# Performance work log

Measured on AMD Instinct MI355X. Metric: run time of the kernel, lower is better.

## Reference

```python
"""Hybrid macaron decoder layer with parallel head groups (Hymba-style integration).

Per layer (pre-RMSNorm everywhere, residual stream shared by all sub-layers):
  x = x + 1/2 * SwiGLU_1(RMSNorm(x))                          # macaron half-step FFN (before mixing)
  h = RMSNorm(x)
  z = h @ W_in   (one combined projection; columns partitioned among head groups)
     -> [u_A | v_A]                 : chunked causal spatial-gating MLP groups (mixer A)
     -> [c_q | c_kv | k_rope]        : multi-head latent attention groups (mixer B)
  y = concat(RMSNorm_g(A(u_A, v_A)), RMSNorm_h(B(c_q, c_kv, k_rope))) @ W_out
  x = x + y
  x = x + 1/2 * SwiGLU_2(RMSNorm(x))                          # macaron half-step FFN (after mixing)

Inputs:  x (BATCH, SEQ, D_MODEL) float32, positions (BATCH, SEQ) int32, per-layer weights
         stacked along a leading DEPTH axis.
Output:  (BATCH, SEQ, D_MODEL) float32.
"""
import jax, jax.numpy as jnp
from jax import lax

D_MODEL = 2048
BATCH = 16
SEQ = 2048
DEPTH = 1

MIX_WIDTH = D_MODEL
GMLP_WIDTH = MIX_WIDTH // 2
GMLP_GROUP_DIM = 128
GMLP_GROUPS = GMLP_WIDTH // GMLP_GROUP_DIM
GMLP_CHUNK = 128
V_HEAD_DIM = 128
MLA_HEADS = (MIX_WIDTH - GMLP_WIDTH) // V_HEAD_DIM
QK_NOPE_DIM = 128
QK_ROPE_DIM = 64
QK_HEAD_DIM = QK_NOPE_DIM + QK_ROPE_DIM
Q_LORA_RANK = 512
KV_LORA_RANK = 512
ROPE_THETA = 10000.0
ATTN_BLOCK = 128
IN_COLS = 2 * GMLP_WIDTH + Q_LORA_RANK + KV_LORA_RANK + QK_ROPE_DIM
D_FF = 5504
EPS = 1e-6


def rmsnorm(x, g):
    """RMS normalisation over the last axis, statistics in float32."""
    x32 = x.astype(jnp.float32)
    y = x32 * lax.rsqrt(jnp.mean(x32 * x32, axis=-1, keepdims=True) + EPS)
    return (y * g.astype(jnp.float32)).astype(x.dtype)


def swiglu(x, w_gate, w_up, w_down):
    return (jax.nn.silu(x @ w_gate) * (x @ w_up)) @ w_down


def rope_tables(positions):
    """positions (B,S) int32 -> cos, sin of shape (B,S,1,QK_ROPE_DIM//2), float32."""
    half = QK_ROPE_DIM // 2
    inv_freq = 1.0 / (ROPE_THETA ** (jnp.arange(half, dtype=jnp.float32) / half))
    ang = positions.astype(jnp.float32)[..., None] * inv_freq
    return jnp.cos(ang)[:, :, None, :], jnp.sin(ang)[:, :, None, :]


def apply_rope(x, cos, sin):
    """Half-split rotary on x (B,S,H,QK_ROPE_DIM)."""
    x1, x2 = jnp.split(x.astype(jnp.float32), 2, axis=-1)
    return jnp.concatenate([x1 * cos - x2 * sin, x2 * cos + x1 * sin], axis=-1).astype(x.dtype)


def gmlp_mixer(z, v_norm_g, w_s, b_s):
    """Chunked causal spatial gating: u * (tril(W_s) v + b) inside each 128-position chunk.
    z: (B,S,2*GMLP_WIDTH); w_s: (G,T,T); b_s: (G,T). Returns (B,S,GMLP_WIDTH)."""
    B, S, _ = z.shape
    z = jax.nn.gelu(z, approximate=False)
    u, v = jnp.split(z, 2, axis=-1)
    v = rmsnorm(v, v_norm_g)
    n_chunks = S // GMLP_CHUNK
    v = v.reshape(B, n_chunks, GMLP_CHUNK, GMLP_GROUPS, GMLP_GROUP_DIM)
    w_causal = jnp.tril(w_s)
    mixed = jnp.einsum('gts,bcsgd->bctgd', w_causal, v) + b_s.T[None, None, :, :, None]
    return u * mixed.reshape(B, S, GMLP_WIDTH)


def mla_mixer(c_q, c_kv, k_rope, cos, sin, q_norm_g, w_q_up, kv_norm_g, w_kv_up,
              q_head_g, k_head_g):
    """Multi-head latent attention with decoupled rotary key and per-head QK RMS-norm.
    c_q (B,S,Q_LORA_RANK), c_kv (B,S,KV_LORA_RANK), k_rope (B,S,QK_ROPE_DIM).
    Returns (B,S,MLA_HEADS,V_HEAD_DIM)."""
    B, S, _ = c_q.shape
    q = (rmsnorm(c_q, q_norm_g) @ w_q_up).reshape(B, S, MLA_HEADS, QK_HEAD_DIM)
    kv = (rmsnorm(c_kv, kv_norm_g) @ w_kv_up).reshape(B, S, MLA_HEADS, QK_NOPE_DIM + V_HEAD_DIM)
    k_nope, v = jnp.split(kv, [QK_NOPE_DIM], axis=-1)
    k_r = jnp.broadcast_to(k_rope[:, :, None, :], (B, S, MLA_HEADS, QK_ROPE_DIM))
    k = jnp.concatenate([k_nope, k_r], axis=-1)
    q = rmsnorm(q, q_head_g)
    k = rmsnorm(k, k_head_g)
    q = jnp.concatenate([q[..., :QK_NOPE_DIM], apply_rope(q[..., QK_NOPE_DIM:], cos, sin)], axis=-1)
    k = jnp.concatenate([k[..., :QK_NOPE_DIM], apply_rope(k[..., QK_NOPE_DIM:], cos, sin)], axis=-1)
    scale = QK_HEAD_DIM ** -0.5
    outs = []
    for i in range(S // ATTN_BLOCK):
        q_blk = q[:, i * ATTN_BLOCK:(i + 1) * ATTN_BLOCK]
        kv_len = (i + 1) * ATTN_BLOCK
        s = jnp.einsum('bqhd,bkhd->bhqk', q_blk, k[:, :kv_len]).astype(jnp.float32) * scale
        q_pos = i * ATTN_BLOCK + jnp.arange(ATTN_BLOCK)
        mask = q_pos[:, None] >= jnp.arange(kv_len)[None, :]
        s = jnp.where(mask[None, None], s, jnp.float32(-1e30))
        p = jax.nn.softmax(s, axis=-1).astype(v.dtype)
        outs.append(jnp.einsum('bhqk,bkhd->bqhd', p, v[:, :kv_len]))
    return jnp.concatenate(outs, axis=1)


def setup_inputs(seed: int = 0) -> dict:
    key = jax.random.key(seed)
    ks = jax.random.split(key, 32)
    f32 = jnp.float32

    def normal(k, shape, scale):
        return jax.random.normal(k, shape, f32) * scale

    def gain(k, shape):
        return 1.0 + 0.05 * jax.random.normal(k, shape, f32)

    L = DEPTH
    x = jax.random.normal(ks[0], (BATCH, SEQ, D_MODEL), f32)
    offsets = jax.random.randint(ks[1], (BATCH, 1), 0, 4096, dtype=jnp.int32)
    positions = (offsets + jnp.arange(SEQ, dtype=jnp.int32)[None, :]).astype(jnp.int32)
    return {
        "x": x,
        "positions": positions,
        "ffn1_norm_g": gain(ks[2], (L, D_MODEL)),
        "ffn1_w_gate": normal(ks[3], (L, D_MODEL, D_FF), D_MODEL ** -0.5),
        "ffn1_w_up": normal(ks[4], (L, D_MODEL, D_FF), D_MODEL ** -0.5),
        "ffn1_w_down": normal(ks[5], (L, D_FF, D_MODEL), D_FF ** -0.5),
        "mix_norm_g": gain(ks[6], (L, D_MODEL)),
        "w_in": normal(ks[7], (L, D_MODEL, IN_COLS), D_MODEL ** -0.5),
        "gmlp_v_norm_g": gain(ks[8], (L, GMLP_WIDTH)),
        "gmlp_w_s": normal(ks[9], (L, GMLP_GROUPS, GMLP_CHUNK, GMLP_CHUNK), 0.5 * GMLP_CHUNK ** -0.5),
        "gmlp_b_s": 1.0 + 0.1 * jax.random.normal(ks[10], (L, GMLP_GROUPS, GMLP_CHUNK), f32),
        "mla_q_norm_g": gain(ks[11], (L, Q_LORA_RANK)),
        "mla_w_q_up": normal(ks[12], (L, Q_LORA_RANK, MLA_HEADS * QK_HEAD_DIM), Q_LORA_RANK ** -0.5),
        "mla_kv_norm_g": gain(ks[13], (L, KV_LORA_RANK)),
        "mla_w_kv_up": normal(ks[14], (L, KV_LORA_RANK, MLA_HEADS * (QK_NOPE_DIM + V_HEAD_DIM)), KV_LORA_RANK ** -0.5),
        "mla_q_head_g": gain(ks[15], (L, QK_HEAD_DIM)),
        "mla_k_head_g": gain(ks[16], (L, QK_HEAD_DIM)),
        "gmlp_out_g": gain(ks[17], (L, GMLP_GROUPS, GMLP_GROUP_DIM)),
        "mla_out_g": gain(ks[18], (L, MLA_HEADS, V_HEAD_DIM)),
        "w_out": normal(ks[19], (L, MIX_WIDTH, D_MODEL), MIX_WIDTH ** -0.5),
        "ffn2_norm_g": gain(ks[20], (L, D_MODEL)),
        "ffn2_w_gate": normal(ks[21], (L, D_MODEL, D_FF), D_MODEL ** -0.5),
        "ffn2_w_up": normal(ks[22], (L, D_MODEL, D_FF), D_MODEL ** -0.5),
        "ffn2_w_down": normal(ks[23], (L, D_FF, D_MODEL), D_FF ** -0.5),
    }


def reference(x, positions, ffn1_norm_g, ffn1_w_gate, ffn1_w_up, ffn1_w_down, mix_norm_g, w_in,
              gmlp_v_norm_g, gmlp_w_s, gmlp_b_s, mla_q_norm_g, mla_w_q_up, mla_kv_norm_g,
              mla_w_kv_up, mla_q_head_g, mla_k_head_g, gmlp_out_g, mla_out_g, w_out,
              ffn2_norm_g, ffn2_w_gate, ffn2_w_up, ffn2_w_down):
    B, S, _ = x.shape
    cos, sin = rope_tables(positions)
    split_pts = [2 * GMLP_WIDTH, 2 * GMLP_WIDTH + Q_LORA_RANK,
                 2 * GMLP_WIDTH + Q_LORA_RANK + KV_LORA_RANK]
    for l in range(DEPTH):
        x = x + 0.5 * swiglu(rmsnorm(x, ffn1_norm_g[l]), ffn1_w_gate[l], ffn1_w_up[l], ffn1_w_down[l])
        h = rmsnorm(x, mix_norm_g[l])
        z = h @ w_in[l]
        z_a, c_q, c_kv, k_rope = jnp.split(z, split_pts, axis=-1)
        y_a = gmlp_mixer(z_a, gmlp_v_norm_g[l], gmlp_w_s[l], gmlp_b_s[l])
        y_a = rmsnorm(y_a.reshape(B, S, GMLP_GROUPS, GMLP_GROUP_DIM), gmlp_out_g[l])
        y_b = mla_mixer(c_q, c_kv, k_rope, cos, sin, mla_q_norm_g[l], mla_w_q_up[l],
                        mla_kv_norm_g[l], mla_w_kv_up[l], mla_q_head_g[l], mla_k_head_g[l])
        y_b = rmsnorm(y_b, mla_out_g[l])
        y = jnp.concatenate([y_a.reshape(B, S, GMLP_WIDTH), y_b.reshape(B, S, MLA_HEADS * V_HEAD_DIM)], axis=-1)
        x = x + y @ w_out[l]
        x = x + 0.5 * swiglu(rmsnorm(x, ffn2_norm_g[l]), ffn2_w_gate[l], ffn2_w_up[l], ffn2_w_down[l])
    return x
```

## Files before the change

kernel.hip:

```cpp
#include <hip/hip_runtime.h>
#include <hip/hip_cooperative_groups.h>
#include <cstdio>
#include <cstdint>
#include <cstddef>
namespace cg = cooperative_groups;

#ifndef MK_MULTI
#define MK_MULTI 0
#endif

constexpr int BATCH = 16, SEQ = 2048, DM = 2048, MTOK = BATCH * SEQ, DFF = 5504, NGU = 2 * DFF;
constexpr int ZLD = 3328;
constexpr int NH = 8, QKD = 192, VD = 128, QW = NH * QKD  ;
constexpr float EPS = 1e-6f;

namespace pg8 {
#define PG8_LAS __attribute__((address_space(3)))
typedef unsigned short bf16_t;
typedef short bf16x8 __attribute__((ext_vector_type(8)));
typedef float f32x4 __attribute__((ext_vector_type(4)));
typedef float f32x2 __attribute__((ext_vector_type(2)));
typedef unsigned u32x4 __attribute__((ext_vector_type(4)));
typedef unsigned u32x2 __attribute__((ext_vector_type(2)));
typedef __bf16 bf16x2_t __attribute__((ext_vector_type(2)));
// ... 125 lines not shown
#define PG8_SCHED __builtin_amdgcn_sched_barrier(0)
    Unit cur, nxt; int ui = 0;
    if (!S.next(0, cur)) return;
    f32x4 acc[2][2][4][2];
#pragma unroll
    for (int a = 0; a < 2; ++a)
#pragma unroll
        for (int b = 0; b < 2; ++b)
#pragma unroll
            for (int m = 0; m < 4; ++m)
#pragma unroll
                for (int n = 0; n < 2; ++n) acc[a][b][m][n] = (f32x4){0.f, 0.f, 0.f, 0.f};
    bf16x8 At[4][2], B0[2][2], B1[2][2];
    const char* cA = (const char*)g.A + (size_t)cur.pm * tstepA; const char* cB = (const char*)g.Bt + (size_t)cur.pn * tstepB;
    PG8_STAGE(PG8_SB(0, 0), cB, voffB); PG8_STAGE(PG8_SB(0, 1), cB + hstepB, voffB); PG8_STAGE(PG8_SA(0, 0), cA, voffA); PG8_STAGE(PG8_SA(0, 1), cA + hstepA, voffA);
    if (wr == 1) PG8_BAR;
    PG8_WAIT_V(2); PG8_BAR;
    PG8_STAGE(PG8_SB(1, 0), cB + kstep, voffB); PG8_STAGE(PG8_SA(1, 0), cA + kstep, voffA); PG8_STAGE(PG8_SB(1, 1), cB + hstepB + kstep, voffB);
    PG8_WAIT_V(6); PG8_BAR;
    for (;;) {
        const bool has_next = S.next(ui + 1, nxt);
        const char* nA = has_next ? (const char*)g.A + (size_t)nxt.pm * tstepA : cA; const char* nB = has_next ? (const char*)g.Bt + (size_t)nxt.pn * tstepB : cB;
        for (int t = 0; t < nt; t += 2) {
            const bool last = (t == nt - 2);
            const char* a1 = cA + (size_t)(t + 1) * kstep;
            const char* a2 = last ? nA : cA + (size_t)(t + 2) * kstep; const char* b2 = last ? nB : cB + (size_t)(t + 2) * kstep;
            const char* a3 = a2 + kstep; const char* b3 = b2 + kstep;
            PG8_LDB(B0, 0, 0); PG8_LDB(B1, 0, 1); PG8_SCHED; PG8_LDA(At, 0, 0); PG8_STAGE(PG8_SA(1, 1), a1 + hstepA, voffA);
            PG8_WAIT_V(8); PG8_WAIT_L(0); PG8_BAR; PG8_MMA(0, 0, At, B0); PG8_MMA(0, 1, At, B1); PG8_BAR; PG8_SCHED;
            PG8_LDA(At, 0, 1); PG8_STAGE(PG8_SB(0, 0), b2, voffB); PG8_STAGE(PG8_SB(0, 1), b2 + hstepB, voffB); PG8_STAGE(PG8_SA(0, 0), a2, voffA);
            PG8_WAIT_V(8); PG8_WAIT_L(0); PG8_BAR; PG8_MMA(1, 0, At, B0); PG8_MMA(1, 1, At, B1); PG8_BAR; PG8_SCHED;
            PG8_LDB(B0, 1, 0); PG8_LDB(B1, 1, 1); PG8_SCHED; PG8_LDA(At, 1, 0); PG8_STAGE(PG8_SA(0, 1), a2 + hstepA, voffA);
            PG8_WAIT_V(8); PG8_WAIT_L(0); PG8_BAR; PG8_MMA(0, 0, At, B0); PG8_MMA(0, 1, At, B1); PG8_BAR; PG8_SCHED;
            PG8_LDA(At, 1, 1); PG8_STAGE(PG8_SB(1, 0), b3, voffB); PG8_STAGE(PG8_SB(1, 1), b3 + hstepB, voffB); PG8_STAGE(PG8_SA(1, 0), a3, voffA);
            PG8_WAIT_V(8); PG8_WAIT_L(0); PG8_BAR; PG8_MMA(1, 0, At, B0); PG8_MMA(1, 1, At, B1); PG8_BAR; PG8_SCHED;
        }
        if (wr == 0) PG8_BAR;
        E(acc, cur, wr, wc, fr, fq);
        if (!has_next) break;
#pragma unroll
        for (int a = 0; a < 2; ++a)
#pragma unroll
            for (int b = 0; b < 2; ++b)
#pragma unroll
                for (int m = 0; m < 4; ++m)
#pragma unroll
                    for (int n = 0; n < 2; ++n) acc[a][b][m][n] = (f32x4){0.f, 0.f, 0.f, 0.f};
        cur = nxt; cA = nA; cB = nB; ++ui;
        if (wr == 1) PG8_BAR;
    }
    PG8_WAIT_V(0);
    PG8_BAR;
#undef PG8_SA
#undef PG8_SB
#undef PG8_STAGE
#undef PG8_LDA
#undef PG8_LDB
#undef PG8_MMA
#undef PG8_WAIT_V
#undef PG8_WAIT_L
#undef PG8_BAR
#undef PG8_SCHED
}
}

#define LAS __attribute__((address_space(3)))
typedef unsigned short bf16;
typedef float f32x4 __attribute__((ext_vector_type(4)));
typedef float f32x16 __attribute__((ext_vector_type(16)));
typedef short bf16x8 __attribute__((ext_vector_type(8)));
typedef unsigned u32x4 __attribute__((ext_vector_type(4)));
typedef unsigned u32x2 __attribute__((ext_vector_type(2)));
using pg8::cvt_pk_bf16;
__device__ __forceinline__ float bf_lo(unsigned u) { return __uint_as_float(u << 16); }
__device__ __forceinline__ float bf_hi(unsigned u) { return __uint_as_float(u & 0xffff0000u); }
__device__ __forceinline__ float wave_sum(float v) {
#pragma unroll
    for (int o = 1; o < 64; o <<= 1) v += __shfl_xor(v, o);
    return v;
}

constexpr size_t MiB = 1u << 20;
constexpr size_t WS_WGU1 = 2 * MiB, WS_WD1 = 46 * MiB, WS_WGU2 = 68 * MiB, WS_WD2 = 112 * MiB, WS_WIN = 134 * MiB, WS_WQ = 147 * MiB + MiB / 2, WS_WK = 149 * MiB, WS_WV = 150 * MiB, WS_WOUT = 151 * MiB;
constexpr size_t WS_SS = 0;
constexpr size_t WS_XB2 = 632 * MiB;
constexpr size_t WS_XN = 160 * MiB;
constexpr size_t WS_Y = WS_XN;
constexpr size_t WS_H = 288 * MiB;
constexpr size_t WS_Z = 288 * MiB;
constexpr size_t WS_QRAW = 496 * MiB;
constexpr size_t WS_KRAW = 632 * MiB;
constexpr size_t WS_VT = 696 * MiB;
constexpr size_t WS_Q = 760 * MiB;
constexpr size_t WS_K = 856 * MiB;
constexpr size_t WS_END = 952 * MiB;
static_assert(WS_WGU1 + (size_t)NGU * DM * 2 <= WS_WD1 && WS_WD1 + (size_t)DM * DFF * 2 <= WS_WGU2 && WS_WGU2 + (size_t)NGU * DM * 2 <= WS_WD2 && WS_WD2 + (size_t)DM * DFF * 2 <= WS_WIN, "ws map 1");
static_assert(WS_WIN + (size_t)ZLD * DM * 2 <= WS_WQ && WS_WQ + (size_t)QW * 512 * 2 <= WS_WK && WS_WK + 1024 * 512 * 2 <= WS_WV && WS_WV + 1024 * 512 * 2 <= WS_WOUT && WS_WOUT + (size_t)DM * DM * 2 <= WS_XN, "ws map 2");
static_assert(WS_XN + (size_t)MTOK * DM * 2 <= WS_H && WS_H + (size_t)MTOK * DFF * 2 <= WS_KRAW && WS_Z + (size_t)MTOK * ZLD * 2 <= WS_QRAW && WS_QRAW + (size_t)MTOK * QW * 2 <= WS_KRAW, "ws map 3");
static_assert(WS_KRAW + (size_t)MTOK * 1024 * 2 <= WS_VT && WS_VT + (size_t)MTOK * 1024 * 2 <= WS_Q && WS_Q + (size_t)MTOK * QW * 2 <= WS_K && WS_K + (size_t)MTOK * QW * 2 <= WS_END, "ws map 4");

__device__ __forceinline__ unsigned f2bf(float f) { unsigned u = __builtin_bit_cast(unsigned, f); return (u + 0x7fffu + ((u >> 16) & 1u)) >> 16; }
__device__ __forceinline__ unsigned pk2(float lo, float hi) { return f2bf(lo) | (f2bf(hi) << 16); }
__device__ __forceinline__ void transpose_item(const float* W, int N, bf16* dst  , int K, int k0, int n0, LAS float* scr, int lane, const float* gk  ) {
    float wv[32];
#pragma unroll
    for (int i = 0; i < 32; ++i) { const int kk = 2 * i + (lane >> 5); wv[i] = W[(size_t)(k0 + kk) * N + n0 + (lane & 31)]; }
    if (gk) {
#pragma unroll
        for (int i = 0; i < 32; ++i) wv[i] *= gk[k0 + 2 * i + (lane >> 5)];
    }
#pragma unroll
    for (int i = 0; i < 32; ++i) { const int kk = 2 * i + (lane >> 5); scr[kk * 33 + (lane & 31)] = wv[i]; }
    asm volatile("s_waitcnt lgkmcnt(0)" ::: "memory");
    const int c = lane & 7;
#pragma unroll
    for (int j = 0; j < 4; ++j) { const int n = (lane >> 3) + 8 * j; const LAS float* s = scr + (8 * c) * 33 + n;
        u32x4 o; o.x = pk2(s[0 * 33], s[1 * 33]); o.y = pk2(s[2 * 33], s[3 * 33]); o.z = pk2(s[4 * 33], s[5 * 33]); o.w = pk2(s[6 * 33], s[7 * 33]);
        *(u32x4*)(dst + (size_t)n * K + k0 + 8 * c) = o; }
    asm volatile("s_waitcnt lgkmcnt(0)" ::: "memory");
}
__device__ __forceinline__ void rms_row_to_bf16(const float* xrow, const float* g, bf16* orow, int lane) {
    const f32x4* xr = (const f32x4*)xrow + lane; const f32x4* gr = (const f32x4*)g + lane;
    f32x4 v[8]; float s = 0.f;
#pragma unroll
    for (int j = 0; j < 8; ++j) { v[j] = xr[64 * j]; s += (v[j].x * v[j].x + v[j].y * v[j].y) + (v[j].z * v[j].z + v[j].w * v[j].w); }
    const float r = 1.0f / sqrtf(wave_sum(s) * (1.0f / DM) + EPS);
    u32x2* o8 = (u32x2*)orow + lane;
#pragma unroll
    for (int j = 0; j < 8; ++j) { const f32x4 gg = gr[64 * j]; u32x2 w; w.x = cvt_pk_bf16(v[j].x * r * gg.x, v[j].y * r * gg.y); w.y = cvt_pk_bf16(v[j].z * r * gg.z, v[j].w * r * gg.w); o8[64 * j] = w; }
}

__device__ __forceinline__ void p0_weights(LAS unsigned char* lds, unsigned char* ws, const float* wg1, const float* wu1, const float* wd1, const float* wg2, const float* wu2, const float* wd2,
                                           const float* win, const float* wq, const float* wkv, const float* wout, const float* g_mix, const float* g_ffn2, const float* g_q, const float* g_kv, int gw, int NGW, int wave, int lane) {
    LAS float* scr = (LAS float*)(lds + wave * 8448);
    constexpr int I_F = (DM / 64) * (DFF / 32);
    constexpr int I_IN = (DM / 64) * (3136 / 32), I_Q = (512 / 64) * (QW / 32), I_KV = (512 / 64) * (2048 / 32), I_O = (DM / 64) * (DM / 32);
    constexpr int NITEMS = 6 * I_F + I_IN + I_Q + I_KV + I_O;
    for (int it = gw; it < NITEMS; it += NGW) {
        int r = it;
        if (r < 6 * I_F) {
            const int which = r / I_F; r -= which * I_F; const int ffn = which / 3, kind = which % 3;
            if (kind < 2) { const float* W = wg1; if (which == 1) W = wu1; if (which == 3) W = wg2; if (which == 4) W = wu2; bf16* D = (bf16*)(ws + (ffn ? WS_WGU2 : WS_WGU1));
                const int nblk = DFF / 32, kb = r / nblk, nb = r % nblk, n0 = nb * 32; const int drow = (n0 / 128) * 256 + (n0 % 128) + kind * 128;
                transpose_item(W, DFF, D + (size_t)drow * DM, DM, kb * 64, n0, scr, lane, ffn ? g_ffn2 : nullptr); }
            else { const float* W = wd1; if (ffn) W = wd2; bf16* D = (bf16*)(ws + (ffn ? WS_WD2 : WS_WD1));
                const int nblk = DM / 32, kb = r / nblk, nb = r % nblk, n0 = nb * 32;
                transpose_item(W, DM, D + (size_t)n0 * DFF, DFF, kb * 64, n0, scr, lane, nullptr); }
            continue;
        }
        r -= 6 * I_F;
        if (r < I_IN) { const int nblk = 3136 / 32, kb = r / nblk, nb = r % nblk, n0 = nb * 32; transpose_item(win, 3136, (bf16*)(ws + WS_WIN) + (size_t)n0 * DM, DM, kb * 64, n0, scr, lane, g_mix); continue; }
        r -= I_IN;
        if (r < I_Q) { const int nblk = QW / 32, kb = r / nblk, nb = r % nblk, n0 = nb * 32; transpose_item(wq, QW, (bf16*)(ws + WS_WQ) + (size_t)n0 * 512, 512, kb * 64, n0, scr, lane, g_q); continue; }
        r -= I_Q;
        if (r < I_KV) { const int nblk = 2048 / 32, kb = r / nblk, nb = r % nblk, n0 = nb * 32; const int h = n0 >> 8, c = n0 & 255;
            bf16* D = (c < 128) ? (bf16*)(ws + WS_WK) + (size_t)(h * 128 + c) * 512 : (bf16*)(ws + WS_WV) + (size_t)(h * 128 + c - 128) * 512;
            transpose_item(wkv, 2048, D, 512, kb * 64, n0, scr, lane, g_kv); continue; }
        r -= I_KV;
        { const int nblk = DM / 32, kb = r / nblk, nb = r % nblk, n0 = nb * 32; transpose_item(wout, DM, (bf16*)(ws + WS_WOUT) + (size_t)n0 * DM, DM, kb * 64, n0, scr, lane, nullptr); }
    }
    { float* ssz = (float*)(ws + WS_SS); for (int i = gw * 64 + lane; i < 5 * MTOK; i += NGW * 64) ssz[i] = 0.f; }
    { u32x4* z = (u32x4*)((bf16*)(ws + WS_WIN) + (size_t)3136 * DM); const int n16 = (ZLD - 3136) * DM * 2 / 16;
      for (int i = gw * 64 + lane; i < n16; i += NGW * 64) z[i] = (u32x4){0u, 0u, 0u, 0u}; }
}

__device__ __forceinline__ void znorm_seg16(bf16* p, const float* g, float invn, int lane, int nvec  ) {
    u32x4 a[2]; float s = 0.f;
#pragma unroll
    for (int j = 0; j < 2; ++j) if (j < nvec) { a[j] = *(const u32x4*)(p + j * 512 + lane * 8);
#pragma unroll
        for (int k = 0; k < 4; ++k) { const float lo = bf_lo(a[j][k]), hi = bf_hi(a[j][k]); s += lo * lo + hi * hi; } }
    const float r = 1.0f / sqrtf(wave_sum(s) * invn + EPS);
#pragma unroll
    for (int j = 0; j < 2; ++j) if (j < nvec) { const f32x4 g0 = *(const f32x4*)(g + j * 512 + lane * 8), g1 = *(const f32x4*)(g + j * 512 + lane * 8 + 4); u32x4 w;
        w.x = cvt_pk_bf16(bf_lo(a[j].x) * r * g0.x, bf_hi(a[j].x) * r * g0.y); w.y = cvt_pk_bf16(bf_lo(a[j].y) * r * g0.z, bf_hi(a[j].y) * r * g0.w);
        w.z = cvt_pk_bf16(bf_lo(a[j].z) * r * g1.x, bf_hi(a[j].z) * r * g1.y); w.w = cvt_pk_bf16(bf_lo(a[j].w) * r * g1.z, bf_hi(a[j].w) * r * g1.w);
        *(u32x4*)(p + j * 512 + lane * 8) = w; }
}

__device__ const double ROPE_REV[32] = {0.15915494309189535, 0.11934937021124886, 0.08949940160889101, 0.06711508300522726, 0.050329212104487035, 0.03774158471741977, 0.0283021958306234, 0.02122365276477766,
    0.015915494309189534, 0.011934937021124886, 0.008949940160889102, 0.006711508300522725, 0.005032921210448704, 0.003774158471741977, 0.00283021958306234, 0.0021223652764777662,
    0.0015915494309189536, 0.0011934937021124885, 0.0008949940160889102, 0.0006711508300522726, 0.0005032921210448703, 0.00037741584717419774, 0.00028302195830623395, 0.0002122365276477766,
    0.00015915494309189535, 0.00011934937021124886, 8.949940160889102e-05, 6.711508300522725e-05, 5.0329212104487035e-05, 3.774158471741978e-05, 2.8302195830623396e-05, 2.122365276477766e-05};
constexpr float QSCALE = 0.07216878364870322f * 1.4426950408889634f;
struct QKIn { u32x4 a0, a1; u32x2 r1, r2; };
__device__ __forceinline__ QKIn qk_load(const bf16* nope, const bf16* rope, int j) {
    QKIn q; q.a0 = *(const u32x4*)(nope + 16 * j); q.a1 = *(const u32x4*)(nope + 16 * j + 8); q.r1 = *(const u32x2*)(rope + 4 * j); q.r2 = *(const u32x2*)(rope + 32 + 4 * j); return q;
}
__device__ __forceinline__ void qk_finish(const QKIn& in, const float* g, bf16* dst, const float (&cs)[4], const float (&sn)[4], int j, float oscale) {
    const u32x4 a0 = in.a0, a1 = in.a1; const u32x2 r1 = in.r1, r2 = in.r2;
    float x[16], y1[4], y2[4];
#pragma unroll
    for (int k = 0; k < 4; ++k) { x[2 * k] = bf_lo(a0[k]); x[2 * k + 1] = bf_hi(a0[k]); x[8 + 2 * k] = bf_lo(a1[k]); x[8 + 2 * k + 1] = bf_hi(a1[k]); }
    y1[0] = bf_lo(r1.x); y1[1] = bf_hi(r1.x); y1[2] = bf_lo(r1.y); y1[3] = bf_hi(r1.y);
    y2[0] = bf_lo(r2.x); y2[1] = bf_hi(r2.x); y2[2] = bf_lo(r2.y); y2[3] = bf_hi(r2.y);
    float s = 0.f;
#pragma unroll
    for (int k = 0; k < 16; ++k) s += x[k] * x[k];
#pragma unroll
    for (int k = 0; k < 4; ++k) s += y1[k] * y1[k] + y2[k] * y2[k];
    s += __shfl_xor(s, 1); s += __shfl_xor(s, 2); s += __shfl_xor(s, 4);
    const float r = 1.0f / sqrtf(s * (1.0f / QKD) + EPS);
    const f32x4 g0 = *(const f32x4*)(g + 16 * j), g1 = *(const f32x4*)(g + 16 * j + 4), g2 = *(const f32x4*)(g + 16 * j + 8), g3 = *(const f32x4*)(g + 16 * j + 12);
    const f32x4 ga = *(const f32x4*)(g + 128 + 4 * j), gb = *(const f32x4*)(g + 160 + 4 * j);
    const float ro = r * oscale;
    u32x4 w0, w1;
    w0.x = cvt_pk_bf16(x[0] * ro * g0.x, x[1] * ro * g0.y); w0.y = cvt_pk_bf16(x[2] * ro * g0.z, x[3] * ro * g0.w); w0.z = cvt_pk_bf16(x[4] * ro * g1.x, x[5] * ro * g1.y); w0.w = cvt_pk_bf16(x[6] * ro * g1.z, x[7] * ro * g1.w);
    w1.x = cvt_pk_bf16(x[8] * ro * g2.x, x[9] * ro * g2.y); w1.y = cvt_pk_bf16(x[10] * ro * g2.z, x[11] * ro * g2.w); w1.z = cvt_pk_bf16(x[12] * ro * g3.x, x[13] * ro * g3.y); w1.w = cvt_pk_bf16(x[14] * ro * g3.z, x[15] * ro * g3.w);
    *(u32x4*)(dst + 16 * j) = w0; *(u32x4*)(dst + 16 * j + 8) = w1;
    float o1[4], o2[4];
#pragma unroll
    for (int k = 0; k < 4; ++k) { const float a = y1[k] * r * ga[k], b = y2[k] * r * gb[k]; o1[k] = (a * cs[k] - b * sn[k]) * oscale; o2[k] = (b * cs[k] + a * sn[k]) * oscale; }
    u32x2 v1, v2; v1.x = cvt_pk_bf16(o1[0], o1[1]); v1.y = cvt_pk_bf16(o1[2], o1[3]); v2.x = cvt_pk_bf16(o2[0], o2[1]); v2.y = cvt_pk_bf16(o2[2], o2[3]);
    *(u32x2*)(dst + 128 + 4 * j) = v1; *(u32x2*)(dst + 160 + 4 * j) = v2;
}
__device__ __forceinline__ void rope_cs(int pos, int j, float (&cs)[4], float (&sn)[4]) {
#pragma unroll
    for (int k = 0; k < 4; ++k) { const double rev = (double)pos * ROPE_REV[4 * j + k]; const float fr = (float)(rev - __builtin_floor(rev)); cs[k] = __builtin_amdgcn_cosf(fr); sn[k] = __builtin_amdgcn_sinf(fr); }
}
__device__ __forceinline__ void qk_token2(int t0, int t1, const int* positions, const bf16* Qraw, const bf16* Kraw, const bf16* Z, const float* qg, const float* kg, bf16* Q, bf16* K, int lane) {
    const int h = lane >> 3, j = lane & 7; const int p0 = positions[t0], p1 = positions[t1];
    const QKIn q0 = qk_load(Qraw + (size_t)t0 * QW + h * QKD, Qraw + (size_t)t0 * QW + h * QKD + 128, j), k0 = qk_load(Kraw + (size_t)t0 * 1024 + h * 128, Z + (size_t)t0 * ZLD + 3072, j);
    const QKIn q1 = qk_load(Qraw + (size_t)t1 * QW + h * QKD, Qraw + (size_t)t1 * QW + h * QKD + 128, j), k1 = qk_load(Kraw + (size_t)t1 * 1024 + h * 128, Z + (size_t)t1 * ZLD + 3072, j);
    float cs[4], sn[4];
    rope_cs(p0, j, cs, sn);
    qk_finish(q0, qg, Q + (size_t)t0 * QW + h * QKD, cs, sn, j, QSCALE); qk_finish(k0, kg, K + (size_t)t0 * QW + h * QKD, cs, sn, j, 1.0f);
    rope_cs(p1, j, cs, sn);
    qk_finish(q1, qg, Q + (size_t)t1 * QW + h * QKD, cs, sn, j, QSCALE); qk_finish(k1, kg, K + (size_t)t1 * QW + h * QKD, cs, sn, j, 1.0f);
}

namespace att {
constexpr int KP = 400, VP = 144, KBYTES = 64 * KP, VBYTES = 128 * VP, STAGE = KBYTES + VBYTES;
#define MFMA32(a, b, c) __builtin_amdgcn_mfma_f32_32x32x16_bf16((a), (b), (c), 0, 0, 0)
__device__ __forceinline__ void attn_unit(LAS unsigned char* lds, const bf16* Q, const bf16* K, const bf16* Vt, bf16* Y, const float* gout, int b, int h, int qb, const int tid) {
    const int lane = tid & 63, r32 = lane & 31, hi = lane >> 5; const int wid = __builtin_amdgcn_readfirstlane(tid >> 6);
    const int q0 = qb * 256, qrow = q0 + wid * 32 + r32;
    const size_t tok0 = (size_t)b * SEQ;
    bf16x8 qf[12];
    { const bf16* qp = Q + (tok0 + qrow) * QW + h * QKD + hi * 8;
#pragma unroll
      for (int dk = 0; dk < 12; ++dk) qf[dk] = *(const bf16x8*)(qp + dk * 16); }
    const bf16* ksrc = K + (tok0 + (tid >> 3)) * QW + h * QKD + (tid & 7) * 8;
    const unsigned kdst = (tid >> 3) * KP + (tid & 7) * 16;
    const bf16* vsrc = Vt + (size_t)(h * VD + (tid >> 2)) * MTOK + tok0 + (tid & 3) * 8;
    const unsigned vdst = KBYTES + (tid >> 2) * VP + (tid & 3) * 16;
    const int NT = 4 * (qb + 1), my_last = 4 * qb + (wid >> 1);
    u32x4 kr[3], vr[2];
#pragma unroll
    for (int i = 0; i < 3; ++i) kr[i] = *(const u32x4*)(ksrc + i * 64);
#pragma unroll
    for (int i = 0; i < 2; ++i) vr[i] = *(const u32x4*)(vsrc + i * 32);
    __syncthreads();
#pragma unroll
    for (int i = 0; i < 3; ++i) *(LAS u32x4*)(lds + kdst + i * 128) = kr[i];
#pragma unroll
    for (int i = 0; i < 2; ++i) *(LAS u32x4*)(lds + vdst + i * 64) = vr[i];
    __syncthreads();
    const int pim = (r32 & 16) + ((r32 >> 2) & 1) * 8 + ((r32 >> 3) & 1) * 4 + (r32 & 3);
    const unsigned koff = pim * KP + hi * 16, voff = KBYTES + r32 * VP + hi * 16;
    f32x16 o[4];
#pragma unroll
    for (int d = 0; d < 4; ++d)
#pragma unroll
        for (int r = 0; r < 16; ++r) o[d][r] = 0.f;
    float m_run = -1e30f, l_run = 0.f;
    for (int t = 0; t < NT; ++t) {
        const unsigned bo = (t & 1) * STAGE;
        const bool more = (t + 1 < NT);
        if (more) {
#pragma unroll
            for (int i = 0; i < 3; ++i) kr[i] = *(const u32x4*)(ksrc + (size_t)(t + 1) * 64 * QW + i * 64);
#pragma unroll
            for (int i = 0; i < 2; ++i) vr[i] = *(const u32x4*)(vsrc + (t + 1) * 64 + i * 32);
        }
        if (t <= my_last) {
            f32x16 s0, s1;
#pragma unroll
            for (int r = 0; r < 16; ++r) { s0[r] = 0.f; s1[r] = 0.f; }
#pragma unroll
            for (int dk = 0; dk < 12; ++dk) {
                const bf16x8 k0 = *(const LAS bf16x8*)(lds + bo + koff + dk * 32), k1 = *(const LAS bf16x8*)(lds + bo + koff + 32 * KP + dk * 32);
                s0 = MFMA32(k0, qf[dk], s0); s1 = MFMA32(k1, qf[dk], s1);
            }
            if (t >= 4 * qb) {
                const int kb0 = 64 * t + 8 * hi;
#pragma unroll
                for (int r = 0; r < 16; ++r) { const int key = kb0 + 16 * (r >> 3) + (r & 7); if (key > qrow) s0[r] = -1e30f; if (key + 32 > qrow) s1[r] = -1e30f; }
            }
            float mx = s0[0];
#pragma unroll
            for (int r = 1; r < 16; ++r) mx = fmaxf(mx, s0[r]);
#pragma unroll
            for (int r = 0; r < 16; ++r) mx = fmaxf(mx, s1[r]);
            mx = fmaxf(mx, __shfl_xor(mx, 32));
            const float m_new = fmaxf(m_run, mx), alpha = __builtin_amdgcn_exp2f(m_run - m_new);
            m_run = m_new;
            float ls = 0.f;
#pragma unroll
            for (int r = 0; r < 16; ++r) { s0[r] = __builtin_amdgcn_exp2f(s0[r] - m_new); s1[r] = __builtin_amdgcn_exp2f(s1[r] - m_new); ls += s0[r] + s1[r]; }
            l_run = l_run * alpha + ls;
#pragma unroll
            for (int d = 0; d < 4; ++d)
#pragma unroll
                for (int r = 0; r < 16; ++r) o[d][r] *= alpha;
            u32x4 pw[4];
#pragma unroll
            for (int c = 0; c < 2; ++c) {
                pw[c] = (u32x4){cvt_pk_bf16(s0[8 * c], s0[8 * c + 1]), cvt_pk_bf16(s0[8 * c + 2], s0[8 * c + 3]), cvt_pk_bf16(s0[8 * c + 4], s0[8 * c + 5]), cvt_pk_bf16(s0[8 * c + 6], s0[8 * c + 7])};
                pw[2 + c] = (u32x4){cvt_pk_bf16(s1[8 * c], s1[8 * c + 1]), cvt_pk_bf16(s1[8 * c + 2], s1[8 * c + 3]), cvt_pk_bf16(s1[8 * c + 4], s1[8 * c + 5]), cvt_pk_bf16(s1[8 * c + 6], s1[8 * c + 7])};
            }
#pragma unroll
            for (int kc = 0; kc < 4; ++kc) {
                const bf16x8 pf = __builtin_bit_cast(bf16x8, pw[kc]);
#pragma unroll
                for (int d = 0; d < 4; ++d) { const bf16x8 vf = *(const LAS bf16x8*)(lds + bo + voff + d * 32 * VP + kc * 32); o[d] = MFMA32(vf, pf, o[d]); }
            }
        }
        if (more) {
            const unsigned nb = ((t + 1) & 1) * STAGE;
#pragma unroll
            for (int i = 0; i < 3; ++i) *(LAS u32x4*)(lds + nb + kdst + i * 128) = kr[i];
#pragma unroll
            for (int i = 0; i < 2; ++i) *(LAS u32x4*)(lds + nb + vdst + i * 64) = vr[i];
        }
        __syncthreads();
    }
    const float l = l_run + __shfl_xor(l_run, 32), inv = 1.0f / l;
    float ss = 0.f;
#pragma unroll
    for (int d = 0; d < 4; ++d)
#pragma unroll
        for (int r = 0; r < 16; ++r) { o[d][r] *= inv; ss += o[d][r] * o[d][r]; }
    ss += __shfl_xor(ss, 32);
    const float rn = 1.0f / sqrtf(ss * (1.0f / VD) + EPS);
    bf16* yp = Y + (tok0 + qrow) * DM + 1024 + h * VD + 4 * hi; const float* gp = gout + h * VD + 4 * hi;
#pragma unroll
    for (int d = 0; d < 4; ++d)
#pragma unroll
        for (int r4 = 0; r4 < 4; ++r4) { const f32x4 g = *(const f32x4*)(gp + 32 * d + 8 * r4); u32x2 w;
            w.x = cvt_pk_bf16(o[d][4 * r4] * rn * g.x, o[d][4 * r4 + 1] * rn * g.y); w.y = cvt_pk_bf16(o[d][4 * r4 + 2] * rn * g.z, o[d][4 * r4 + 3] * rn * g.w);
            *(u32x2*)(yp + 32 * d + 8 * r4) = w; }
}
}

namespace gm {
constexpr int WP = 272;
constexpr int WBYTES = 128 * WP;
__device__ __forceinline__ void gmlp_phase(LAS unsigned char* lds, const bf16* Z, const float* w_s, const float* b_s, const float* gout, const float* ssv, const float* gv, bf16* Y, int vcu, int G, const int tid) {
    const int lane = tid & 63, l16 = lane & 15, q4 = lane >> 4; const int wid = __builtin_amdgcn_readfirstlane(tid >> 6);
    int gcur = -1;
    u32x4 vreg[4]; float rvreg[4];
    if (vcu < 2048) { const int g = vcu & 7; const size_t tok0 = (size_t)(vcu >> 3) * 128;
#pragma unroll
        for (int i = 0; i < 4; ++i) { const int p = tid + 512 * i, s = p >> 4, seg = p & 15; vreg[i] = *(const u32x4*)(Z + (tok0 + s) * ZLD + 1024 + g * 128 + seg * 8); rvreg[i] = ssv[tok0 + s]; } }
    for (int un = vcu; un < 2048; un += G) {
        const int g = un & 7, bc = un >> 3;
        const size_t tok0 = (size_t)bc * 128;
        __syncthreads();
        if (g != gcur) {
            gcur = g;
#pragma unroll
            for (int i = 0; i < 8; ++i) { const int p = tid + 512 * i, t = p >> 5, s = (p & 31) * 4; const f32x4 w = *(const f32x4*)(w_s + (size_t)g * 16384 + t * 128 + s);
                u32x2 o; o.x = cvt_pk_bf16(s <= t ? w.x : 0.f, s + 1 <= t ? w.y : 0.f); o.y = cvt_pk_bf16(s + 2 <= t ? w.z : 0.f, s + 3 <= t ? w.w : 0.f);
                *(LAS u32x2*)(lds + t * WP + s * 2) = o; }
        }
#pragma unroll
        for (int i = 0; i < 4; ++i) { const int p = tid + 512 * i, s = p >> 4, seg = p & 15; const u32x4 v = vreg[i];
            const float rv = __builtin_amdgcn_rsqf(rvreg[i] * (1.0f / 1024.0f) + EPS); const f32x4 g0 = *(const f32x4*)(gv + g * 128 + seg * 8), g1 = *(const f32x4*)(gv + g * 128 + seg * 8 + 4);
            LAS unsigned short* dst = (LAS unsigned short*)(lds + WBYTES + (seg * 8) * WP + s * 2);
            const unsigned w0 = cvt_pk_bf16(bf_lo(v.x) * rv * g0.x, bf_hi(v.x) * rv * g0.y), w1 = cvt_pk_bf16(bf_lo(v.y) * rv * g0.z, bf_hi(v.y) * rv * g0.w);
            const unsigned w2 = cvt_pk_bf16(bf_lo(v.z) * rv * g1.x, bf_hi(v.z) * rv * g1.y), w3 = cvt_pk_bf16(bf_lo(v.w) * rv * g1.z, bf_hi(v.w) * rv * g1.w);
            dst[0 * (WP / 2)] = (unsigned short)(w0 & 0xffffu); dst[1 * (WP / 2)] = (unsigned short)(w0 >> 16); dst[2 * (WP / 2)] = (unsigned short)(w1 & 0xffffu); dst[3 * (WP / 2)] = (unsigned short)(w1 >> 16);
            dst[4 * (WP / 2)] = (unsigned short)(w2 & 0xffffu); dst[5 * (WP / 2)] = (unsigned short)(w2 >> 16); dst[6 * (WP / 2)] = (unsigned short)(w3 & 0xffffu); dst[7 * (WP / 2)] = (unsigned short)(w3 >> 16); }
        if (un + G < 2048) { const int gn = (un + G) & 7; const size_t tokn = (size_t)((un + G) >> 3) * 128;
#pragma unroll
            for (int i = 0; i < 4; ++i) { const int p = tid + 512 * i, s = p >> 4, seg = p & 15; vreg[i] = *(const u32x4*)(Z + (tokn + s) * ZLD + 1024 + gn * 128 + seg * 8); rvreg[i] = ssv[tokn + s]; } }
        const int tt = 16 * wid + l16; const float bs = b_s[g * 128 + tt];
        const bf16* up = Z + (tok0 + tt) * ZLD + g * 128 + 4 * q4;
        u32x2 ureg[8];
#pragma unroll
        for (int d = 0; d < 8; ++d) ureg[d] = *(const u32x2*)(up + 16 * d);
        __syncthreads();
        pg8::f32x4 acc[8];
#pragma unroll
        for (int d = 0; d < 8; ++d) acc[d] = (pg8::f32x4){0.f, 0.f, 0.f, 0.f};
        const int nsb = (wid >> 1) + 1;
        for (int sb = 0; sb < nsb; ++sb) {
            const bf16x8 wf = *(const LAS bf16x8*)(lds + (16 * wid + l16) * WP + sb * 64 + q4 * 16);
#pragma unroll
            for (int d = 0; d < 8; ++d) { const bf16x8 vf = *(const LAS bf16x8*)(lds + WBYTES + (16 * d + l16) * WP + sb * 64 + q4 * 16); acc[d] = __builtin_amdgcn_mfma_f32_16x16x32_bf16(vf, wf, acc[d], 0, 0, 0); }
        }
        const int t = tt;
        float ss = 0.f;
#pragma unroll
        for (int d = 0; d < 8; ++d) { const u32x2 uu = ureg[d];
            acc[d][0] = bf_lo(uu.x) * (acc[d][0] + bs); acc[d][1] = bf_hi(uu.x) * (acc[d][1] + bs); acc[d][2] = bf_lo(uu.y) * (acc[d][2] + bs); acc[d][3] = bf_hi(uu.y) * (acc[d][3] + bs);
            ss += (acc[d][0] * acc[d][0] + acc[d][1] * acc[d][1]) + (acc[d][2] * acc[d][2] + acc[d][3] * acc[d][3]); }
        ss += __shfl_xor(ss, 16); ss += __shfl_xor(ss, 32);
        const float rn = 1.0f / sqrtf(ss * (1.0f / 128.0f) + EPS);
        bf16* yp = Y + (tok0 + t) * DM + g * 128 + 4 * q4; const float* gp = gout + g * 128 + 4 * q4;
#pragma unroll
        for (int d = 0; d < 8; ++d) { const f32x4 gg = *(const f32x4*)(gp + 16 * d); u32x2 w; w.x = cvt_pk_bf16(acc[d][0] * rn * gg.x, acc[d][1] * rn * gg.y); w.y = cvt_pk_bf16(acc[d][2] * rn * gg.z, acc[d][3] * rn * gg.w);
            *(u32x2*)(yp + 16 * d) = w; }
    }
}
}

constexpr int LDS_BYTES = 147456;
constexpr int NPHASE = 10;
#ifndef DUP_MASK
#define DUP_MASK 0
#endif
struct Args { const float* in[24]; float* out; unsigned char* ws; int ph_lo, ph_hi; };
static_assert(offsetof(Args, out) == 192 && offsetof(Args, ws) == 200, "kernarg offsets");

__global__ void __launch_bounds__(512, 2) fwd_megakernel(Args a) {
    extern __shared__ __attribute__((aligned(16))) unsigned char lds_raw[];
    LAS unsigned char* lds = (LAS unsigned char*)lds_raw;
    cg::grid_group grid = cg::this_grid();
    const int G = gridDim.x, bx = blockIdx.x; const int vcu = (G % 8 == 0) ? (bx % 8) * (G / 8) + bx / 8 : bx;
    const int NGW = G * 8;
    for (int ph = a.ph_lo; ph < a.ph_hi; ++ph) {
    int rep = 0;
phase_again:
    int tid = threadIdx.x; asm volatile("" : "+v"(tid));
    const __attribute__((address_space(4))) char* kp = (const __attribute__((address_space(4))) char*)__builtin_amdgcn_kernarg_segment_ptr(); asm volatile("" : "+s"(kp));
#define KIN(i) (*(const float* const __attribute__((address_space(4)))*)(kp + 8 * (i)))
    unsigned char* ws = *(unsigned char* const __attribute__((address_space(4)))*)(kp + 200); float* out = *(float* const __attribute__((address_space(4)))*)(kp + 192);
    const int lane = tid & 63, wave = __builtin_amdgcn_readfirstlane(tid >> 6), gw = vcu * 8 + wave;
    bf16* XN = (bf16*)(ws + WS_XN); bf16* Yb = (bf16*)(ws + WS_Y); bf16* H = (bf16*)(ws + WS_H); bf16* Z = (bf16*)(ws + WS_Z);
    bf16* QRAW = (bf16*)(ws + WS_QRAW); bf16* KRAW = (bf16*)(ws + WS_KRAW); bf16* VT = (bf16*)(ws + WS_VT); bf16* Qb = (bf16*)(ws + WS_Q); bf16* Kb = (bf16*)(ws + WS_K);
        const bool is_gemm = (ph == 1 || ph == 2 || ph == 3 || ph == 4 || ph == 7 || ph == 8 || ph == 9);
        float* SS = (float*)(ws + WS_SS); bf16* XB1 = (bf16*)out;
        if (is_gemm) {
            const int nsub = (ph == 4) ? 3 : 1;
            for (int sub = 0; sub < nsub; ++sub) {
                pg8::Gemm g; pg8::Epi E; E.mode = 0; E.O = nullptr; E.ldc = 0; E.base = nullptr; E.base_bf = nullptr; E.out = nullptr; E.alpha = 0.f; E.rs = nullptr; E.rs_invn = 1.0f / DM; E.xb = nullptr; E.ss_out = nullptr;
                if (ph == 1) { g = pg8::Gemm{XN, (const bf16*)(ws + WS_WGU1), MTOK, NGU, DM, DM, DM}; E.mode = 2; E.O = H; E.ldc = DFF; }
                else if (ph == 8) { g = pg8::Gemm{(const bf16*)(ws + WS_XB2), (const bf16*)(ws + WS_WGU2), MTOK, NGU, DM, DM, DM}; E.mode = 2; E.O = H; E.ldc = DFF; E.rs = SS + MTOK; }
                else if (ph == 2) { g = pg8::Gemm{H, (const bf16*)(ws + WS_WD1), MTOK, DM, DFF, DFF, DFF}; E.mode = 3; E.base = KIN(0); E.ldc = DM; E.alpha = 0.5f; E.xb = XB1; E.ss_out = SS; }
                else if (ph == 9) { g = pg8::Gemm{H, (const bf16*)(ws + WS_WD2), MTOK, DM, DFF, DFF, DFF}; E.mode = 3; E.base_bf = (const bf16*)(ws + WS_XB2); E.out = out; E.ldc = DM; E.alpha = 0.5f; }
                else if (ph == 3) { g = pg8::Gemm{XB1, (const bf16*)(ws + WS_WIN), MTOK, ZLD, DM, DM, DM}; E.mode = 1; E.O = Z; E.ldc = ZLD; E.rs = SS; E.ss_out = SS + 2 * MTOK; }
                else if (ph == 7) { g = pg8::Gemm{Yb, (const bf16*)(ws + WS_WOUT), MTOK, DM, DM, DM, DM}; E.mode = 3; E.base_bf = XB1; E.ldc = DM; E.alpha = 1.0f; E.xb = (bf16*)(ws + WS_XB2); E.ss_out = SS + MTOK; }
                else if (sub == 0) { g = pg8::Gemm{Z + 2048, (const bf16*)(ws + WS_WQ), MTOK, QW, 512, ZLD, 512}; E.O = QRAW; E.ldc = QW; E.rs = SS + 3 * MTOK; E.rs_invn = 1.0f / 512.0f; }
                else if (sub == 1) { g = pg8::Gemm{Z + 2560, (const bf16*)(ws + WS_WK), MTOK, 1024, 512, ZLD, 512}; E.O = KRAW; E.ldc = 1024; E.rs = SS + 4 * MTOK; E.rs_invn = 1.0f / 512.0f; }
                else { g = pg8::Gemm{(const bf16*)(ws + WS_WV), Z + 2560, 1024, MTOK, 512, 512, ZLD}; E.mode = 4; E.O = VT; E.ldc = MTOK; E.rs = SS + 4 * MTOK; E.rs_invn = 1.0f / 512.0f; }
                pg8::StaticOrder S; S.init(g.M, g.N, G, bx, (ph == 2 || ph == 7 || ph == 9) ? 4 : 8);
#ifndef NO_GEMM
                pg8::gemm_phase(lds, g, S, E, tid);
#endif
            }
#ifndef NO_GM
            if (ph == 4) gm::gmlp_phase(lds, Z, KIN(9), KIN(10), KIN(17), SS + 2 * MTOK, KIN(8), Yb, vcu, G, tid);
#endif
        } else if (ph == 0) {
            p0_weights(lds, ws, KIN(3), KIN(4), KIN(5), KIN(21), KIN(22), KIN(23), KIN(7), KIN(12), KIN(14), KIN(19), KIN(6), KIN(20), KIN(11), KIN(13), gw, NGW, wave, lane);
            for (int m = gw; m < MTOK; m += NGW) rms_row_to_bf16(KIN(0) + (size_t)m * DM, KIN(2), XN + (size_t)m * DM, lane);
        } else if (ph == 5) {
            for (int m = gw; m < MTOK; m += 2 * NGW) qk_token2(m, (m + NGW < MTOK) ? m + NGW : m, (const int*)KIN(1), QRAW, KRAW, Z, KIN(15), KIN(16), Qb, Kb, lane);
        } else if (ph == 6) {
            for (int v = vcu; v < 256; v += G) { const int bh = v >> 1, s0 = (v & 1) * 2;
#pragma unroll 1
                for (int i = 0; i < 4; ++i) { const int qb = (i == 0) ? 7 - s0 : (i == 1) ? s0 : (i == 2) ? 6 - s0 : s0 + 1;
#ifndef NO_ATT
                    att::attn_unit(lds, Qb, Kb, VT, Yb, KIN(18), bh >> 3, bh & 7, qb, tid);
#endif
                } }
        }
        if (ph + 1 < a.ph_hi) grid.sync();
#if DUP_MASK
        if (((DUP_MASK >> ph) & 1) && rep == 0) { rep = 1; if (ph + 1 >= a.ph_hi) grid.sync(); goto phase_again; }
#endif
    }
}

extern "C" void kernel_launch(void* const* d_in, const int* in_sizes, int n_in, void* d_out, int out_size, void* d_ws, size_t ws_size, hipStream_t stream) {
    static int grid = 0;
    if (grid == 0) {
        if (n_in != 24 || out_size != MTOK * DM || ws_size < WS_END) { fprintf(stderr, "kernel_launch: unexpected problem (n_in %d, out %d, ws %zu); nothing launched\n", n_in, out_size, ws_size); grid = -1; return; }
        int dev = 0, cus = 0, per_cu = 0;
        if (hipGetDevice(&dev) != hipSuccess || hipDeviceGetAttribute(&cus, hipDeviceAttributeMultiprocessorCount, dev) != hipSuccess) { grid = -1; return; }
        if (hipFuncSetAttribute((const void*)fwd_megakernel, hipFuncAttributeMaxDynamicSharedMemorySize, LDS_BYTES) != hipSuccess) { fprintf(stderr, "kernel_launch: hipFuncSetAttribute failed\n"); grid = -1; return; }
        if (hipOccupancyMaxActiveBlocksPerMultiprocessor(&per_cu, (const void*)fwd_megakernel, 512, LDS_BYTES) != hipSuccess || per_cu < 1) { fprintf(stderr, "kernel_launch: occupancy query says %d\n", per_cu); per_cu = 1; }
        (void)hipGetLastError();
        grid = cus * per_cu;
        if (grid % 8 != 0 || grid > 2048) grid = cus;
    }
    if (grid < 0) return;
    Args a{};
    for (int i = 0; i < 24; ++i) a.in[i] = (const float*)d_in[i];
    a.out = (float*)d_out; a.ws = (unsigned char*)d_ws;
#if MK_MULTI
    for (int ph = 0; ph < NPHASE; ++ph) { a.ph_lo = ph; a.ph_hi = ph + 1; hipLaunchKernelGGL(fwd_megakernel, dim3(grid), dim3(512), LDS_BYTES, stream, a); }
#else
    a.ph_lo = 0; a.ph_hi = NPHASE;
    void* args[] = {&a};
    hipError_t e = hipLaunchCooperativeKernel((const void*)fwd_megakernel, dim3(grid), dim3(512), args, LDS_BYTES, stream);
    if (e != hipSuccess) fprintf(stderr, "kernel_launch: cooperative launch failed: %s (grid %d)\n", hipGetErrorString(e), grid);
#endif
}
```

Before: 5.307 ms.

## Replace cooperative grid sync with hierarchical per-XCD atomic barrier; pad Vt stride

Adds a two-level barrier in workspace memory: blocks first count arrivals per XCD, then one leader per XCD joins a top-level counter, with spin-sleep and a timeout escape. This replaces grid.sync for every phase after the first, aiming to cut cross-die atomic traffic and barrier latency. It also pads the transposed V buffer row stride by 64 elements, likely to avoid channel or cache aliasing on the strided Vt reads in attention. The barrier words are memset each launch, adding a small extra operation, and the timeout path could silently break synchronisation.

New measurement: 5.242 ms. About the same (-1.2%).

```diff
diff --git a/kernel.hip b/kernel.hip
--- a/kernel.hip
+++ b/kernel.hip
@@ -231,6 +231,7 @@
 
 constexpr size_t MiB = 1u << 20;
 constexpr size_t WS_WGU1 = 2 * MiB, WS_WD1 = 46 * MiB, WS_WGU2 = 68 * MiB, WS_WD2 = 112 * MiB, WS_WIN = 134 * MiB, WS_WQ = 147 * MiB + MiB / 2, WS_WK = 149 * MiB, WS_WV = 150 * MiB, WS_WOUT = 151 * MiB;
+constexpr size_t WS_BAR = 1 * MiB;
 constexpr size_t WS_SS = 0;
 constexpr size_t WS_XB2 = 632 * MiB;
 constexpr size_t WS_XN = 160 * MiB;
@@ -240,13 +241,14 @@
 constexpr size_t WS_QRAW = 496 * MiB;
 constexpr size_t WS_KRAW = 632 * MiB;
 constexpr size_t WS_VT = 696 * MiB;
-constexpr size_t WS_Q = 760 * MiB;
-constexpr size_t WS_K = 856 * MiB;
-constexpr size_t WS_END = 952 * MiB;
+constexpr int VT_LD = MTOK + 64;
+constexpr size_t WS_Q = 761 * MiB;
+constexpr size_t WS_K = 857 * MiB;
+constexpr size_t WS_END = 953 * MiB;
 static_assert(WS_WGU1 + (size_t)NGU * DM * 2 <= WS_WD1 && WS_WD1 + (size_t)DM * DFF * 2 <= WS_WGU2 && WS_WGU2 + (size_t)NGU * DM * 2 <= WS_WD2 && WS_WD2 + (size_t)DM * DFF * 2 <= WS_WIN, "ws map 1");
 static_assert(WS_WIN + (size_t)ZLD * DM * 2 <= WS_WQ && WS_WQ + (size_t)QW * 512 * 2 <= WS_WK && WS_WK + 1024 * 512 * 2 <= WS_WV && WS_WV + 1024 * 512 * 2 <= WS_WOUT && WS_WOUT + (size_t)DM * DM * 2 <= WS_XN, "ws map 2");
 static_assert(WS_XN + (size_t)MTOK * DM * 2 <= WS_H && WS_H + (size_t)MTOK * DFF * 2 <= WS_KRAW && WS_Z + (size_t)MTOK * ZLD * 2 <= WS_QRAW && WS_QRAW + (size_t)MTOK * QW * 2 <= WS_KRAW, "ws map 3");
-static_assert(WS_KRAW + (size_t)MTOK * 1024 * 2 <= WS_VT && WS_VT + (size_t)MTOK * 1024 * 2 <= WS_Q && WS_Q + (size_t)MTOK * QW * 2 <= WS_K && WS_K + (size_t)MTOK * QW * 2 <= WS_END, "ws map 4");
+static_assert(WS_KRAW + (size_t)MTOK * 1024 * 2 <= WS_VT && WS_VT + (size_t)VT_LD * 1024 * 2 <= WS_Q && WS_Q + (size_t)MTOK * QW * 2 <= WS_K && WS_K + (size_t)MTOK * QW * 2 <= WS_END, "ws map 4");
 
 __device__ __forceinline__ unsigned f2bf(float f) { unsigned u = __builtin_bit_cast(unsigned, f); return (u + 0x7fffu + ((u >> 16) & 1u)) >> 16; }
 __device__ __forceinline__ unsigned pk2(float lo, float hi) { return f2bf(lo) | (f2bf(hi) << 16); }
@@ -391,7 +393,7 @@
       for (int dk = 0; dk < 12; ++dk) qf[dk] = *(const bf16x8*)(qp + dk * 16); }
     const bf16* ksrc = K + (tok0 + (tid >> 3)) * QW + h * QKD + (tid & 7) * 8;
     const unsigned kdst = (tid >> 3) * KP + (tid & 7) * 16;
-    const bf16* vsrc = Vt + (size_t)(h * VD + (tid >> 2)) * MTOK + tok0 + (tid & 3) * 8;
+    const bf16* vsrc = Vt + (size_t)(h * VD + (tid >> 2)) * VT_LD + tok0 + (tid & 3) * 8;
     const unsigned vdst = KBYTES + (tid >> 2) * VP + (tid & 3) * 16;
     const int NT = 4 * (qb + 1), my_last = 4 * qb + (wid >> 1);
     u32x4 kr[3], vr[2];
@@ -555,6 +557,74 @@
 }
 }
 
+#define XB_TMO      128
+#define XB_XCNT(j)  (256  + 64 * (j))
+#define XB_XSUB(j)  (1280 + 64 * (j))
+#define XB_XGEN(j)  (2304 + 64 * (j))
+#define XB_TOP      3328
+#define XB_TOPGEN   3392
+#define XCD_BAR_WORDS 3456
+#define XB_SPIN_CAP (1u << 18)
+
+__device__ __forceinline__ unsigned xb_ld(unsigned* p)              { return __hip_atomic_load(p, __ATOMIC_RELAXED, __HIP_MEMORY_SCOPE_AGENT); }
+__device__ __forceinline__ unsigned xb_add(unsigned* p, unsigned v) { return __hip_atomic_fetch_add(p, v, __ATOMIC_RELAXED, __HIP_MEMORY_SCOPE_AGENT); }
+__device__ __forceinline__ unsigned xb_xcc_id() { return (unsigned)__builtin_amdgcn_s_getreg((3 << 11) | 20) & 0xFu; }
+#define XB_SPIN(cond, bar) do { unsigned _sp = 0; while (cond) { __builtin_amdgcn_s_sleep(1); \
+    if ((++_sp & 255u) == 0u) { if (xb_ld(&(bar)[XB_TMO])) break; if (_sp > XB_SPIN_CAP) { atomicAdd(&(bar)[XB_TMO], 1u); break; } } } } while (0)
+
+struct XcdBarrier {
+    unsigned* bar; unsigned x;
+    volatile LAS unsigned* st;
+};
+
+__device__ __forceinline__ XcdBarrier xcd_barrier_post(unsigned* bar, volatile LAS unsigned* st) {
+    XcdBarrier b; b.bar = bar; b.x = xb_xcc_id(); b.st = st;
+    if (threadIdx.x == 0) (void)xb_add(&bar[XB_XCNT(b.x)], 1u);
+    return b;
+}
+__device__ __forceinline__ void xcd_barrier_complete(unsigned* bar, unsigned x, unsigned& nloc, unsigned& nx) {
+    const unsigned G = gridDim.x * gridDim.y * gridDim.z;
+    unsigned sum, cnt, mine, sp = 0u;
+    for (;;) {
+        sum = 0u; cnt = 0u; mine = 0u;
+#pragma unroll
+        for (unsigned j = 0; j < 16; ++j) { const unsigned c = xb_ld(&bar[XB_XCNT(j)]); sum += c; cnt += (c > 0u) ? 1u : 0u; mine = (j == x) ? c : mine; }
+        if (sum == G) break;
+        __builtin_amdgcn_s_sleep(1);
+        if ((++sp & 255u) == 0u) { if (xb_ld(&bar[XB_TMO])) break; if (sp > XB_SPIN_CAP) { atomicAdd(&bar[XB_TMO], 1u); break; } }
+    }
+    nloc = mine > 0u ? mine : 1u; nx = cnt > 0u ? cnt : 1u;
+}
+
+__device__ __forceinline__ void xcd_barrier(const XcdBarrier& b) {
+    asm volatile("s_waitcnt vmcnt(0)" ::: "memory");
+    __syncthreads();
+    if (threadIdx.x == 0) {
+        unsigned* bar = b.bar;
+        __builtin_amdgcn_s_waitcnt(0);
+        unsigned nloc = b.st[0], nx = b.st[1];
+        if (nloc == 0u) { xcd_barrier_complete(bar, b.x, nloc, nx); b.st[0] = nloc; b.st[1] = nx; }
+        const unsigned old = xb_add(&bar[XB_XSUB(b.x)], 1u);
+        const unsigned gen = old / nloc;
+        if (old + 1u == (gen + 1u) * nloc) {
+            __builtin_amdgcn_fence(__ATOMIC_RELEASE, "agent");
+            asm volatile("s_waitcnt vmcnt(0)" ::: "memory");
+            const unsigned og = xb_add(&bar[XB_TOP], 1u);
+            const unsigned tg = og / nx;
+            if (og + 1u == (tg + 1u) * nx) xb_add(&bar[XB_TOPGEN], 1u);
+            else XB_SPIN(xb_ld(&bar[XB_TOPGEN]) == tg, bar);
+            __builtin_amdgcn_fence(__ATOMIC_ACQUIRE, "agent");
+            xb_add(&bar[XB_XGEN(b.x)], 1u);
+            asm volatile("s_waitcnt vmcnt(0)" ::: "memory");
+        } else {
+            XB_SPIN(xb_ld(&bar[XB_XGEN(b.x)]) == gen, bar);
+            __builtin_amdgcn_fence(__ATOMIC_ACQUIRE, "agent");
+            asm volatile("s_waitcnt vmcnt(0)" ::: "memory");
+        }
+    }
+    __syncthreads();
+}
+
 constexpr int LDS_BYTES = 147456;
 constexpr int NPHASE = 10;
 #ifndef DUP_MASK
@@ -567,6 +637,10 @@
     extern __shared__ __attribute__((aligned(16))) unsigned char lds_raw[];
     LAS unsigned char* lds = (LAS unsigned char*)lds_raw;
     cg::grid_group grid = cg::this_grid();
+    volatile LAS unsigned* MISC = (volatile LAS unsigned*)(lds + 131072 + 512);
+    if (threadIdx.x < 4) MISC[threadIdx.x] = 0u;
+    __syncthreads();
+    const XcdBarrier bar = xcd_barrier_post((unsigned*)(a.ws + WS_BAR), MISC);
     const int G = gridDim.x, bx = blockIdx.x; const int vcu = (G % 8 == 0) ? (bx % 8) * (G / 8) + bx / 8 : bx;
     const int NGW = G * 8;
     for (int ph = a.ph_lo; ph < a.ph_hi; ++ph) {
@@ -593,7 +667,7 @@
                 else if (ph == 7) { g = pg8::Gemm{Yb, (const bf16*)(ws + WS_WOUT), MTOK, DM, DM, DM, DM}; E.mode = 3; E.base_bf = XB1; E.ldc = DM; E.alpha = 1.0f; E.xb = (bf16*)(ws + WS_XB2); E.ss_out = SS + MTOK; }
                 else if (sub == 0) { g = pg8::Gemm{Z + 2048, (const bf16*)(ws + WS_WQ), MTOK, QW, 512, ZLD, 512}; E.O = QRAW; E.ldc = QW; E.rs = SS + 3 * MTOK; E.rs_invn = 1.0f / 512.0f; }
                 else if (sub == 1) { g = pg8::Gemm{Z + 2560, (const bf16*)(ws + WS_WK), MTOK, 1024, 512, ZLD, 512}; E.O = KRAW; E.ldc = 1024; E.rs = SS + 4 * MTOK; E.rs_invn = 1.0f / 512.0f; }
-                else { g = pg8::Gemm{(const bf16*)(ws + WS_WV), Z + 2560, 1024, MTOK, 512, 512, ZLD}; E.mode = 4; E.O = VT; E.ldc = MTOK; E.rs = SS + 4 * MTOK; E.rs_invn = 1.0f / 512.0f; }
+                else { g = pg8::Gemm{(const bf16*)(ws + WS_WV), Z + 2560, 1024, MTOK, 512, 512, ZLD}; E.mode = 4; E.O = VT; E.ldc = VT_LD; E.rs = SS + 4 * MTOK; E.rs_invn = 1.0f / 512.0f; }
                 pg8::StaticOrder S; S.init(g.M, g.N, G, bx, (ph == 2 || ph == 7 || ph == 9) ? 4 : 8);
 #ifndef NO_GEMM
                 pg8::gemm_phase(lds, g, S, E, tid);
@@ -616,7 +690,7 @@
 #endif
                 } }
         }
-        if (ph + 1 < a.ph_hi) grid.sync();
+        if (ph + 1 < a.ph_hi) { if (ph == 0) grid.sync(); else xcd_barrier(bar); }
 #if DUP_MASK
         if (((DUP_MASK >> ph) & 1) && rep == 0) { rep = 1; if (ph + 1 >= a.ph_hi) grid.sync(); goto phase_again; }
 #endif
@@ -636,6 +710,7 @@
         if (grid % 8 != 0 || grid > 2048) grid = cus;
     }
     if (grid < 0) return;
+    if (hipMemsetAsync((char*)d_ws + WS_BAR, 0, XCD_BAR_WORDS * 4, stream) != hipSuccess) { fprintf(stderr, "kernel_launch: memset of the barrier words failed\n"); return; }
     Args a{};
     for (int i = 0; i < 24; ++i) a.in[i] = (const float*)d_in[i];
     a.out = (float*)d_out; a.ws = (unsigned char*)d_ws;
```
